# Performance work log

Hardware: AMD Instinct MI355X
Metric: run time of the kernel (lower is better)

The kernel has to match this reference:

```python
"""One inference step of a 1-layer hybrid streaming encoder (parallel head groups, Hymba-style).

Per layer: adaLN(c)-modulated RMSNorm -> ONE combined input projection whose columns are split between
  * forgetting-attention heads (FoX): q, k, v (8 heads x 64) and 8 per-head forget-gate logits
  * a short gated convolution group (LFM2 style): gates B, C and input u (512 channels = 8 groups x 64)
Each group's output is RMS-normalised, the two are concatenated and mapped by ONE output projection,
then an adaLN-gated residual add; then an adaLN-modulated squared-ReLU MLP; final adaLN RMSNorm.

Inputs:
  x_prompt (BATCH, SEQ, D_MODEL), x_sample (DEC_BATCH, DEC_SEQ, D_MODEL)
  cache_k, cache_v (DEPTH, DEC_BATCH, PAST_LEN, N_ATT_HEADS, HEAD_DIM)
  cache_logf       (DEPTH, DEC_BATCH, PAST_LEN, N_ATT_HEADS)   per-row log forget values
  cache_conv       (DEPTH, DEC_BATCH, CONV_WIDTH-1, CONV_DIM)  last conv input rows
  c_prompt (BATCH, D_MODEL), c_sample (DEC_BATCH, D_MODEL)      conditioning vectors
  weights (leading DEPTH axis for per-layer arrays)
Returns the tuple:
  (y_prompt (BATCH, SEQ, D_MODEL), y_sample (DEC_BATCH, DEC_SEQ, D_MODEL),
   new_k_prompt (DEPTH, BATCH, SEQ, H, HD), new_v_prompt (DEPTH, BATCH, SEQ, H, HD),
   new_logf_prompt (DEPTH, BATCH, SEQ, H), new_conv_prompt (DEPTH, BATCH, CONV_WIDTH-1, CONV_DIM),
   new_k_sample (DEPTH, DEC_BATCH, DEC_SEQ, H, HD), new_v_sample (DEPTH, DEC_BATCH, DEC_SEQ, H, HD),
   new_logf_sample (DEPTH, DEC_BATCH, DEC_SEQ, H), new_conv_sample (DEPTH, DEC_BATCH, CONV_WIDTH-1, CONV_DIM))
"""
import jax, jax.numpy as jnp
from jax import lax

D_MODEL = 1024
BATCH = 16
SEQ = 4096
DEPTH = 1
DEC_BATCH = 8
DEC_SEQ = 16
PAST_LEN = 4096

N_ATT_HEADS = 8
HEAD_DIM = 64
ATT_DIM = N_ATT_HEADS * HEAD_DIM
N_CONV_GROUPS = 8
CONV_DIM = N_CONV_GROUPS * HEAD_DIM
CONV_WIDTH = 3
D_FF = 4 * D_MODEL
Q_BLOCK = 128
NORM_EPS = 1e-6
PROJ_DIM = 3 * ATT_DIM + N_ATT_HEADS + 3 * CONV_DIM
ATT_SCALE = HEAD_DIM ** -0.5


def rmsnorm(x, g):
    xf = x.astype(jnp.float32)
    y = xf * lax.rsqrt(jnp.mean(xf * xf, axis=-1, keepdims=True) + NORM_EPS)
    return (y * g.astype(jnp.float32)).astype(x.dtype)


def modulate(h, shift, scale):
    return h * (1 + scale[:, None, :]) + shift[:, None, :]


def to_heads(t):
    return t.reshape(t.shape[:-1] + (N_ATT_HEADS, HEAD_DIM))


def mix_inputs(h, w_in, b_f):
    p = h @ w_in
    cuts = [ATT_DIM, 2 * ATT_DIM, 3 * ATT_DIM, 3 * ATT_DIM + N_ATT_HEADS,
            3 * ATT_DIM + N_ATT_HEADS + CONV_DIM, 3 * ATT_DIM + N_ATT_HEADS + 2 * CONV_DIM]
    q, k, v, fl, bg, cg, u = jnp.split(p, cuts, axis=-1)
    logf = jax.nn.log_sigmoid(fl.astype(jnp.float32) + b_f.astype(jnp.float32))
    return to_heads(q), to_heads(k), to_heads(v), logf, bg, cg * u


def fox_prompt(q, k, v, logf):
    B, S = q.shape[0], q.shape[1]
    nb = S // Q_BLOCK
    F = jnp.cumsum(logf, axis=1)
    Fk = F.transpose(0, 2, 1)[:, :, None, :]
    qb = q.reshape(B, nb, Q_BLOCK, N_ATT_HEADS, HEAD_DIM).transpose(1, 0, 2, 3, 4)
    Fqb = F.reshape(B, nb, Q_BLOCK, N_ATT_HEADS).transpose(1, 0, 3, 2)
    kpos = jnp.arange(S)

    def block(args):
        qi, fqi, bi = args
        s = jnp.einsum('bqhd,bkhd->bhqk', qi, k, preferred_element_type=jnp.float32) * ATT_SCALE
        s = s + fqi[..., None] - Fk
        qpos = bi * Q_BLOCK + jnp.arange(Q_BLOCK)
        s = jnp.where(kpos[None, :] <= qpos[:, None], s, -jnp.inf)
        p = jax.nn.softmax(s, axis=-1)
        return jnp.einsum('bhqk,bkhd->bqhd', p.astype(v.dtype), v)

    o = lax.map(block, (qb, Fqb, jnp.arange(nb)))
    return o.transpose(1, 0, 2, 3, 4).reshape(B, S, ATT_DIM)


def fox_sample(q, k, v, logf, ck, cv, clogf):
    B, T = q.shape[0], q.shape[1]
    P = ck.shape[1]
    k_all = jnp.concatenate([ck.astype(k.dtype), k], axis=1)
    v_all = jnp.concatenate([cv.astype(v.dtype), v], axis=1)
    F = jnp.cumsum(jnp.concatenate([clogf.astype(jnp.float32), logf], axis=1), axis=1)
    Fq = F[:, P:].transpose(0, 2, 1)[..., None]
    Fk = F.transpose(0, 2, 1)[:, :, None, :]
    s = jnp.einsum('bqhd,bkhd->bhqk', q, k_all, preferred_element_type=jnp.float32) * ATT_SCALE
    s = s + Fq - Fk
    mask = jnp.arange(P + T)[None, :] <= (P + jnp.arange(T))[:, None]
    s = jnp.where(mask, s, -jnp.inf)
    p = jax.nn.softmax(s, axis=-1)
    o = jnp.einsum('bhqk,bkhd->bqhd', p.astype(v_all.dtype), v_all)
    return o.reshape(B, T, ATT_DIM)


def short_conv(u, prev, w_conv):
    ue = jnp.concatenate([prev.astype(u.dtype), u], axis=1)
    y = lax.conv_general_dilated(ue, w_conv[:, None, :].astype(u.dtype), window_strides=(1,),
                                 padding='VALID', dimension_numbers=('NWC', 'WIO', 'NWC'),
                                 feature_group_count=CONV_DIM)
    return y, ue[:, -(CONV_WIDTH - 1):]


def run_layer(x, c, w_ada, b_ada, g1, g2, w_in, b_f, w_conv, g_att, g_conv, w_out, w_up, w_down,
              attend, conv_prev):
    sh1, sc1, gt1, sh2, sc2, gt2 = jnp.split(jax.nn.silu(c) @ w_ada + b_ada, 6, axis=-1)
    h = modulate(rmsnorm(x, g1), sh1, sc1)
    q, k, v, logf, bg, u = mix_inputs(h, w_in, b_f)
    att = attend(q, k, v, logf)
    cv, conv_state = short_conv(u, conv_prev, w_conv)
    merged = jnp.concatenate([rmsnorm(att, g_att), rmsnorm(bg * cv, g_conv)], axis=-1)
    x = x + gt1[:, None, :] * (merged @ w_out)
    h = modulate(rmsnorm(x, g2), sh2, sc2)
    x = x + gt2[:, None, :] * (jnp.square(jax.nn.relu(h @ w_up)) @ w_down)
    return x, k, v, logf, conv_state


def setup_inputs(seed: int = 0) -> dict:
    key = jax.random.key(seed)
    ks = jax.random.split(key, 24)

    def nrm(k, shape, scale=1.0):
        return jax.random.normal(k, shape, jnp.float32) * scale

    return {
        'x_prompt': nrm(ks[0], (BATCH, SEQ, D_MODEL)),
        'x_sample': nrm(ks[1], (DEC_BATCH, DEC_SEQ, D_MODEL)),
        'cache_k': nrm(ks[2], (DEPTH, DEC_BATCH, PAST_LEN, N_ATT_HEADS, HEAD_DIM)),
        'cache_v': nrm(ks[3], (DEPTH, DEC_BATCH, PAST_LEN, N_ATT_HEADS, HEAD_DIM)),
        'cache_logf': jax.nn.log_sigmoid(3.0 + nrm(ks[4], (DEPTH, DEC_BATCH, PAST_LEN, N_ATT_HEADS))),
        'cache_conv': nrm(ks[5], (DEPTH, DEC_BATCH, CONV_WIDTH - 1, CONV_DIM), 0.5),
        'c_prompt': nrm(ks[6], (BATCH, D_MODEL)),
        'c_sample': nrm(ks[7], (DEC_BATCH, D_MODEL)),
        'w_ada': nrm(ks[8], (DEPTH, D_MODEL, 6 * D_MODEL), 0.2 * D_MODEL ** -0.5),
        'b_ada': nrm(ks[9], (DEPTH, 6 * D_MODEL), 0.01),
        'g_norm1': 1.0 + nrm(ks[10], (DEPTH, D_MODEL), 0.05),
        'g_norm2': 1.0 + nrm(ks[11], (DEPTH, D_MODEL), 0.05),
        'w_in': nrm(ks[12], (DEPTH, D_MODEL, PROJ_DIM), D_MODEL ** -0.5),
        'b_f': 3.0 + nrm(ks[13], (DEPTH, N_ATT_HEADS), 0.5),
        'w_conv': nrm(ks[14], (DEPTH, CONV_WIDTH, CONV_DIM), CONV_WIDTH ** -0.5),
        'g_attn_out': 1.0 + nrm(ks[15], (DEPTH, ATT_DIM), 0.05),
        'g_conv_out': 1.0 + nrm(ks[16], (DEPTH, CONV_DIM), 0.05),
        'w_out': nrm(ks[17], (DEPTH, D_MODEL, D_MODEL), D_MODEL ** -0.5),
        'w_up': nrm(ks[18], (DEPTH, D_MODEL, D_FF), D_MODEL ** -0.5),
        'w_down': nrm(ks[19], (DEPTH, D_FF, D_MODEL), D_FF ** -0.5),
        'w_ada_final': nrm(ks[20], (D_MODEL, 2 * D_MODEL), 0.2 * D_MODEL ** -0.5),
        'b_ada_final': nrm(ks[21], (2 * D_MODEL,), 0.01),
        'g_final': 1.0 + nrm(ks[22], (D_MODEL,), 0.05),
    }


def reference(x_prompt, x_sample, cache_k, cache_v, cache_logf, cache_conv, c_prompt, c_sample,
              w_ada, b_ada, g_norm1, g_norm2, w_in, b_f, w_conv, g_attn_out, g_conv_out, w_out,
              w_up, w_down, w_ada_final, b_ada_final, g_final):
    xp, xs = x_prompt, x_sample
    kp, vp, lp, cp = [], [], [], []
    ksl, vsl, lsl, csl = [], [], [], []
    for l in range(DEPTH):
        lw = (w_ada[l], b_ada[l], g_norm1[l], g_norm2[l], w_in[l], b_f[l], w_conv[l],
              g_attn_out[l], g_conv_out[l], w_out[l], w_up[l], w_down[l])
        prev0 = jnp.zeros((xp.shape[0], CONV_WIDTH - 1, CONV_DIM), xp.dtype)
        xp, k1, v1, f1, s1 = run_layer(xp, c_prompt, *lw, fox_prompt, prev0)
        ck, cv, cf = cache_k[l], cache_v[l], cache_logf[l]
        attend_s = lambda q, k, v, f, ck=ck, cv=cv, cf=cf: fox_sample(q, k, v, f, ck, cv, cf)
        xs, k2, v2, f2, s2 = run_layer(xs, c_sample, *lw, attend_s, cache_conv[l])
        kp.append(k1); vp.append(v1); lp.append(f1); cp.append(s1)
        ksl.append(k2); vsl.append(v2); lsl.append(f2); csl.append(s2)

    def final(x, c):
        sh, sc = jnp.split(jax.nn.silu(c) @ w_ada_final + b_ada_final, 2, axis=-1)
        return modulate(rmsnorm(x, g_final), sh, sc)

    y_prompt = final(xp, c_prompt)
    y_sample = final(xs, c_sample)
    return (y_prompt, y_sample,
            jnp.stack(kp), jnp.stack(vp), jnp.stack(lp), jnp.stack(cp),
            jnp.stack(ksl), jnp.stack(vsl), jnp.stack(lsl), jnp.stack(csl))
```

## Files before the change

kernel.hip:

```cpp
#include <hip/hip_runtime.h>
#include <hip/hip_cooperative_groups.h>
#include <cstdio>
#include <cstdint>
#include <cmath>
namespace cg = cooperative_groups;

constexpr int MP = 65536;
constexpr int MS = 128;
constexpr int MPAD = 65792;
constexpr int DMODEL = 1024, FFD = 4096, NIN = 3072, PROJ = 3080;
constexpr float NORM_EPS = 1e-6f;
constexpr float LOG2E = 1.4426950408889634f;
constexpr float QSCALE = 0.125f * 1.4426950408889634f;
constexpr size_t O_YP = 0, O_YS = 67108864, O_KP = 67239936, O_VP = 100794368, O_LP = 134348800, O_CP = 134873088,
                 O_KS = 134889472, O_VS = 134955008, O_LS = 135020544, O_CS = 135021568;
constexpr size_t MiB = 1u << 20;
constexpr size_t WS_WIN = 0, WS_WOUT = 6 * MiB, WS_WUP = 8 * MiB, WS_WDN = 16 * MiB;
constexpr size_t WS_MOD = 24 * MiB, WS_MODF = 24 * MiB + 640 * 1024, WS_GM2 = 24 * MiB + 896 * 1024, WS_BU = 25 * MiB;
constexpr size_t WS_SST = 25 * MiB + 512 * 1024;
constexpr size_t WS_FS = 26 * MiB, WS_FSS = 28 * MiB, WS_PART = 30 * MiB, WS_SS = 32 * MiB;
constexpr size_t WS_R1 = 40 * MiB;
constexpr size_t R1_XN = WS_R1, R1_Q = WS_R1 + (size_t)MPAD * 2048;
constexpr size_t BUF512 = (size_t)MPAD * 512;
constexpr size_t WS_X1 = WS_R1 + 514 * MiB;
// ... 201 lines not shown
        PG8_STAGE(PG8_SB(0, 0), cB, voffB); PG8_STAGE(PG8_SA(0, 0), cA, voffA); PG8_STAGE(PG8_SB(0, 1), cB + hstep, voffB); PG8_STAGE(PG8_SA(0, 1), cA + hstep, voffA);
        if (wr == 1) PG8_BAR;
        PG8_WAIT_V(4); PG8_BAR;
        PG8_STAGE(PG8_SB(1, 0), cB + kstep, voffB); PG8_STAGE(PG8_SA(1, 0), cA + kstep, voffA); PG8_STAGE(PG8_SB(1, 1), cB + hstep + kstep, voffB);
        PG8_WAIT_V(6); PG8_BAR;
    }
    for (;;) {
        const bool has_next = S.next(ui + 1, nxt);
        const char* nA = has_next ? (const char*)g.A + (size_t)nxt.pm * tstep : cA; const char* nB = has_next ? (const char*)g.Bt + (size_t)nxt.pn * tstep : cB;
        for (int t = 0; t < nt; t += 2) {
            const bool last = (t == nt - 2);
            const char* a1 = cA + (size_t)(t + 1) * kstep;
            const char* a2 = last ? nA : cA + (size_t)(t + 2) * kstep; const char* b2 = last ? nB : cB + (size_t)(t + 2) * kstep;
            const char* a3 = a2 + kstep; const char* b3 = b2 + kstep;
            if (last && has_next) S.a_ready(nxt);
            if constexpr (SP2) {
            PG8_LDB(B0, 0, 0); PG8_LDB(B1, 0, 1); PG8_SCHED; PG8_LDA(At, 0, 0); PG8_STAGE(PG8_SA(1, 1), a1 + hstep, voffA);
            PG8_WAIT_V(8); PG8_WAIT_L(0); PG8_BAR; PG8_MMA(0, 0, At, B0); PG8_MMA(0, 1, At, B1); PG8_BAR; PG8_SCHED;
            PG8_LDA(At, 0, 1); PG8_STAGE(PG8_SB(0, 0), b2, voffB); PG8_STAGE(PG8_SB(0, 1), b2 + hstep, voffB); PG8_STAGE(PG8_SA(0, 0), a2, voffA);
            PG8_WAIT_V(8); PG8_WAIT_L(0); PG8_BAR; PG8_MMA(1, 0, At, B0); PG8_MMA(1, 1, At, B1); PG8_BAR; PG8_SCHED;
            PG8_LDB(B0, 1, 0); PG8_LDB(B1, 1, 1); PG8_SCHED; PG8_LDA(At, 1, 0); PG8_STAGE(PG8_SA(0, 1), a2 + hstep, voffA);
            PG8_WAIT_V(8); PG8_WAIT_L(0); PG8_BAR; PG8_MMA(0, 0, At, B0); PG8_MMA(0, 1, At, B1); PG8_BAR; PG8_SCHED;
            PG8_LDA(At, 1, 1); PG8_STAGE(PG8_SB(1, 0), b3, voffB); PG8_STAGE(PG8_SB(1, 1), b3 + hstep, voffB); PG8_STAGE(PG8_SA(1, 0), a3, voffA);
            PG8_WAIT_V(8); PG8_WAIT_L(0); PG8_BAR; PG8_MMA(1, 0, At, B0); PG8_MMA(1, 1, At, B1); PG8_BAR; PG8_SCHED;
            } else {
            PG8_LDB(B0, 0, 0); PG8_SCHED; PG8_LDA(At, 0, 0); PG8_STAGE(PG8_SA(1, 1), a1 + hstep, voffA);
            PG8_WAIT_L(8); PG8_BAR; PG8_WAIT_L(0); PG8_MMA(0, 0, At, B0); PG8_BAR; PG8_SCHED;
            PG8_LDB(B1, 0, 1); PG8_STAGE(PG8_SB(0, 0), b2, voffB);
            PG8_BAR; PG8_WAIT_L(0); PG8_MMA(0, 1, At, B1); PG8_BAR;
            PG8_LDA(At, 0, 1); PG8_STAGE(PG8_SA(0, 0), a2, voffA);
            PG8_BAR; PG8_WAIT_L(0); PG8_MMA(1, 0, At, B0); PG8_BAR; PG8_SCHED;
            PG8_STAGE(PG8_SB(0, 1), b2 + hstep, voffB);
            PG8_WAIT_V(6); PG8_BAR; PG8_MMA(1, 1, At, B1); PG8_BAR;
            PG8_LDB(B0, 1, 0); PG8_SCHED; PG8_LDA(At, 1, 0); PG8_STAGE(PG8_SA(0, 1), a2 + hstep, voffA);
            PG8_WAIT_L(8); PG8_BAR; PG8_WAIT_L(0); PG8_MMA(0, 0, At, B0); PG8_BAR; PG8_SCHED;
            PG8_LDB(B1, 1, 1); PG8_STAGE(PG8_SB(1, 0), b3, voffB);
            PG8_BAR; PG8_WAIT_L(0); PG8_MMA(0, 1, At, B1); PG8_BAR;
            PG8_LDA(At, 1, 1); PG8_STAGE(PG8_SA(1, 0), a3, voffA);
            PG8_BAR; PG8_WAIT_L(0); PG8_MMA(1, 0, At, B0); PG8_BAR; PG8_SCHED;
            PG8_STAGE(PG8_SB(1, 1), b3 + hstep, voffB);
            PG8_WAIT_V(6); PG8_BAR; PG8_MMA(1, 1, At, B1); PG8_BAR;
            }
        }
        if constexpr (ALIGN_EPI) { if (wr == 0) PG8_BAR; }
        if constexpr (!Epi::AFTER_DRAIN) { E(acc, cur, wr, wc, fr, fq); S.done(cur); }
        if (!has_next) break;
#pragma unroll
        for (int a = 0; a < 2; ++a)
#pragma unroll
            for (int b = 0; b < 2; ++b)
#pragma unroll
                for (int m = 0; m < 4; ++m)
#pragma unroll
                    for (int n = 0; n < 2; ++n) acc[a][b][m][n] = (f32x4){0.f, 0.f, 0.f, 0.f};
        cur = nxt; cA = nA; cB = nB; ++ui;
        if constexpr (ALIGN_EPI) { if (wr == 1) PG8_BAR; }
    }
    PG8_WAIT_V(0);
    if constexpr (!ALIGN_EPI) { if (wr == 0) PG8_BAR; }
    PG8_BAR;
    if constexpr (Epi::AFTER_DRAIN) { E.fused(acc, cur, wr, wc, fr, fq, lds, wid, lane); S.done(cur); }
#undef PG8_SA
#undef PG8_SB
#undef PG8_STAGE
#undef PG8_LDA
#undef PG8_LDB
#undef PG8_MMA
#undef PG8_WAIT_V
#undef PG8_WAIT_L
#undef PG8_BAR
#undef PG8_SCHED
}
}

#define LAS __attribute__((address_space(3)))
typedef unsigned short bf16;
typedef float f32x4 __attribute__((ext_vector_type(4)));
typedef unsigned u32x4 __attribute__((ext_vector_type(4)));
typedef unsigned u32x2 __attribute__((ext_vector_type(2)));
typedef short bf16x8 __attribute__((ext_vector_type(8)));
typedef short s16x4 __attribute__((ext_vector_type(4)));
typedef float f32x16 __attribute__((ext_vector_type(16)));
#define LDS_WAIT() asm volatile("s_waitcnt lgkmcnt(0)" ::: "memory")
__device__ __forceinline__ float wave_sum(float v) {
#pragma unroll
    for (int o = 1; o < 64; o <<= 1) v += __shfl_xor(v, o);
    return v;
}
__device__ __forceinline__ float wave_max(float v) {
#pragma unroll
    for (int o = 1; o < 64; o <<= 1) v = fmaxf(v, __shfl_xor(v, o));
    return v;
}
__device__ __forceinline__ float bf2f(unsigned b) { return __uint_as_float(b << 16); }
__device__ __forceinline__ unsigned f2bf(float f) { unsigned u = __float_as_uint(f); return (u + 0x7fffu + ((u >> 16) & 1u)) >> 16; }
__device__ __forceinline__ unsigned pk2(float lo, float hi) { return pg8::cvt_pk_bf16(lo, hi); }
__device__ __forceinline__ void unpack8(const u32x4 w, float (&v)[8]) {
    v[0] = bf2f(w.x & 0xffffu); v[1] = __uint_as_float(w.x & 0xffff0000u); v[2] = bf2f(w.y & 0xffffu); v[3] = __uint_as_float(w.y & 0xffff0000u);
    v[4] = bf2f(w.z & 0xffffu); v[5] = __uint_as_float(w.z & 0xffff0000u); v[6] = bf2f(w.w & 0xffffu); v[7] = __uint_as_float(w.w & 0xffff0000u);
}
__device__ __forceinline__ u32x4 pack8f(const float (&v)[8]) { u32x4 w; w.x = pk2(v[0], v[1]); w.y = pk2(v[2], v[3]); w.z = pk2(v[4], v[5]); w.w = pk2(v[6], v[7]); return w; }

struct Args { const float* in[23]; float* out; unsigned char* ws; };
enum { I_XP = 0, I_XS, I_CK, I_CV, I_CLF, I_CCONV, I_CP, I_CS, I_WADA, I_BADA, I_G1, I_G2, I_WIN, I_BF, I_WCONV, I_GATT, I_GCONV, I_WOUT, I_WUP, I_WDN, I_WADAF, I_BADAF, I_GF };

constexpr int NWAVES = 8, NTHR = 512;
constexpr int RING_BYTES = 131072, LDS_BYTES = 147456;

__device__ __forceinline__ void gemv24_group(const LAS float* A, LAS float* red, const float* W, int pitch, int col0, const float* bias, float* out, int opitch, int tid) {
    const int c = tid & 31, kg = tid >> 5;
    float acc[24];
#pragma unroll
    for (int r = 0; r < 24; ++r) acc[r] = 0.f;
    const float* wp = W + (size_t)(kg * 64) * pitch + col0 + c;
    const LAS float* ap = A + kg * 64;
#pragma unroll 2
    for (int k4 = 0; k4 < 16; ++k4) {
        const float w0 = wp[0], w1 = wp[pitch], w2 = wp[2 * (size_t)pitch], w3 = wp[3 * (size_t)pitch]; wp += 4 * (size_t)pitch;
#pragma unroll
        for (int r = 0; r < 24; ++r) { const f32x4 a = *(const LAS f32x4*)(ap + r * 1024 + k4 * 4); acc[r] += (a[0] * w0 + a[1] * w1) + (a[2] * w2 + a[3] * w3); }
    }
#pragma unroll
    for (int r = 0; r < 24; ++r) acc[r] += __shfl_xor(acc[r], 32);
    const int wid = tid >> 6, lane = tid & 63;
    if (lane < 32) {
#pragma unroll
        for (int r = 0; r < 24; ++r) red[(wid * 24 + r) * 32 + c] = acc[r];
    }
    __syncthreads();
    for (int o = tid; o < 768; o += NTHR) {
        const int r = o >> 5, cc = o & 31; float s = 0.f;
#pragma unroll
        for (int w = 0; w < 8; ++w) s += red[(w * 24 + r) * 32 + cc];
        if (bias) s += bias[col0 + cc];
        out[(size_t)r * opitch + col0 + cc] = s;
    }
    __syncthreads();
}

__device__ __forceinline__ void transpose_item(const float* W, int pitch, int K, bf16* WT, int k0, int nsrc0, int ndst0, LAS float* scr, int lane) {
#pragma unroll 8
    for (int i = 0; i < 32; ++i) { const int kk = 2 * i + (lane >> 5); scr[kk * 33 + (lane & 31)] = W[(size_t)(k0 + kk) * pitch + nsrc0 + (lane & 31)]; }
    LDS_WAIT(); asm volatile("" ::: "memory");
    const int c = lane & 7;
#pragma unroll
    for (int j = 0; j < 4; ++j) { const int n = (lane >> 3) + 8 * j; const LAS float* s = scr + (8 * c) * 33 + n;
        u32x4 o; o.x = pk2(s[0 * 33], s[1 * 33]); o.y = pk2(s[2 * 33], s[3 * 33]); o.z = pk2(s[4 * 33], s[5 * 33]); o.w = pk2(s[6 * 33], s[7 * 33]);
        *(u32x4*)(WT + (size_t)(ndst0 + n) * K + k0 + 8 * c) = o; }
    LDS_WAIT(); asm volatile("" ::: "memory");
}

namespace att {
constexpr int SEQ = 4096, D = 64, DM = 512, QB = 256, QBLK = 32, KVBLK = 64, NW = 8;
constexpr int SLOTB = 8192;
constexpr int NSLOT = 3;
constexpr int LDS_K = 0, LDS_V = NSLOT * SLOTB, LDS_WS = 2 * NSLOT * SLOTB, LDS_OST = LDS_WS + 2048, LDS_F = LDS_OST + NW * 4096, LDS_END = LDS_F + 16384;
static_assert(LDS_END <= RING_BYTES, "attention LDS");
__device__ __forceinline__ int crow(int r, int hi) { return (r & 3) + 8 * (r >> 2) + 4 * hi; }
__device__ __forceinline__ void cmask(f32x16& p0, f32x16& p1, int jb, int qrel, int hi) {
    const float NEG = -INFINITY; const int kb = 64 * jb + 4 * hi;
#pragma unroll
    for (int r = 0; r < 16; ++r) { const int kv = kb + (r & 3) + 8 * (r >> 2); if (kv > qrel) p0[r] = NEG; if (kv + 32 > qrel) p1[r] = NEG; }
}
__device__ __forceinline__ void glds16(const void* gsrc, unsigned lds_dst) { unsigned keep;
    asm volatile("s_mov_b32 %0, m0\n\ts_mov_b32 m0, %2\n\ts_nop 0\n\tglobal_load_lds_dwordx4 %1, off\n\ts_mov_b32 m0, %0" : "=&s"(keep) : "v"(gsrc), "s"(lds_dst) : "memory"); }
__device__ __forceinline__ float max3f(float a, float b, float c) { return fmaxf(fmaxf(a, b), c); }
__device__ __forceinline__ float rowmax(const f32x16& p0, const f32x16& p1) {
    float a = max3f(p0[0], p0[1], p1[0]), b = max3f(p0[2], p0[3], p1[1]); a = max3f(a, p1[2], p1[3]);
#pragma unroll
    for (int r = 4; r < 16; r += 4) { a = max3f(a, p0[r], p0[r + 1]); b = max3f(b, p0[r + 2], p0[r + 3]); a = max3f(a, p1[r], p1[r + 1]); b = max3f(b, p1[r + 2], p1[r + 3]); }
    const float m = fmaxf(a, b);
    auto rr = __builtin_amdgcn_permlane32_swap(__float_as_uint(m), __float_as_uint(m), false, false);
    return fmaxf(__uint_as_float(rr[0]), __uint_as_float(rr[1]));
}
// ... 276 lines not shown
    float v[8]; float run = 0.f;
#pragma unroll
    for (int i = 0; i < 8; ++i) { run += src[(size_t)(tid * 8 + i) * 8]; v[i] = run; }
    float inc = run;
#pragma unroll
    for (int o = 1; o < 64; o <<= 1) { const float t = __shfl_up(inc, o); if (lane >= o) inc += t; }
    if (lane == 63) sm[wid] = inc;
    __syncthreads();
    float off = inc - run;
    for (int w = 0; w < wid; ++w) off += sm[w];
    float* dst = smp ? (float*)(a.ws + WS_FSS) + (size_t)s * 4112 : (float*)(a.ws + WS_FS) + (size_t)s * 4096;
#pragma unroll
    for (int i = 0; i < 8; ++i) dst[tid * 8 + i] = (off + v[i]) * LOG2E;
    if (smp && tid == NTHR - 1) {
        float r2 = off + v[7];
        for (int i = 0; i < 16; ++i) { r2 += a.out[O_LS + (size_t)(b * 16 + i) * 8 + h]; dst[4096 + i] = r2 * LOG2E; }
    }
    __syncthreads();
}

__device__ __forceinline__ f32x4 thin_gemm(const bf16* A, int lda, const bf16* Bt, int ldb, int kbeg, int klen, int n0, int wave, int lane) {
    const int fr = lane & 15, fq = lane >> 4;
    const bf16* ap = A + (size_t)(16 * wave + fr) * lda + kbeg + 8 * fq;
    const bf16* bp = Bt + (size_t)(n0 + fr) * ldb + kbeg + 8 * fq;
    f32x4 acc0 = {0.f, 0.f, 0.f, 0.f}, acc1 = {0.f, 0.f, 0.f, 0.f};
#pragma unroll 4
    for (int k = 0; k < klen; k += 64) {
        const bf16x8 a0 = *(const bf16x8*)(ap + k), b0 = *(const bf16x8*)(bp + k), a1 = *(const bf16x8*)(ap + k + 32), b1 = *(const bf16x8*)(bp + k + 32);
        acc0 = __builtin_amdgcn_mfma_f32_16x16x32_bf16(b0, a0, acc0, 0, 0, 0);
        acc1 = __builtin_amdgcn_mfma_f32_16x16x32_bf16(b1, a1, acc1, 0, 0, 0);
    }
    return acc0 + acc1;
}

#ifndef REP_GEMM
#define REP_GEMM 1
#endif
__global__ void __launch_bounds__(NTHR, 2) hymba_fwd(Args a) {
    extern __shared__ __attribute__((aligned(16))) unsigned char lds_raw[];
    LAS unsigned char* lds = (LAS unsigned char*)lds_raw;
    cg::grid_group grid = cg::this_grid();
    const int tid = threadIdx.x, lane = tid & 63; const int wave = __builtin_amdgcn_readfirstlane(tid >> 6);
    const int G = gridDim.x, bx = blockIdx.x;
    const int vcu = (G % 8 == 0) ? (bx % 8) * (G / 8) + bx / 8 : bx;
    const int gw = vcu * NWAVES + wave, NGW = G * NWAVES;
    unsigned char* ws = a.ws;
    float* mod = (float*)(ws + WS_MOD); float* modf = (float*)(ws + WS_MODF); float* gm2 = (float*)(ws + WS_GM2); float* BU = (float*)(ws + WS_BU);
    bf16* Win_t = (bf16*)(ws + WS_WIN); bf16* Wout_t = (bf16*)(ws + WS_WOUT); bf16* Wup_t = (bf16*)(ws + WS_WUP); bf16* Wdn_t = (bf16*)(ws + WS_WDN);
    bf16* XN = (bf16*)(ws + R1_XN); bf16* QB = (bf16*)(ws + R1_Q); bf16* Hb = (bf16*)(ws + WS_R1);
    float* SST = (float*)(ws + WS_SST);
    float* X1 = (float*)(ws + WS_X1); bf16* A2 = (bf16*)(ws + WS_A2); float* SS = (float*)(ws + WS_SS);

    {
        LAS float* A = (LAS float*)lds; LAS float* red = (LAS float*)(lds + 98304);
        for (int i = tid; i < 24 * 1024; i += NTHR) { const int r = i >> 10, k = i & 1023; const float c = (r < 16) ? a.in[I_CP][r * 1024 + k] : a.in[I_CS][(r - 16) * 1024 + k]; A[i] = c / (1.f + __expf(-c)); }
        __syncthreads();
        for (int grp = bx; grp < 256; grp += G) {
            const int col = grp * 32;
            if (col < 6144) gemv24_group(A, red, a.in[I_WADA], 6144, col, a.in[I_BADA], mod, 6144, tid);
            else gemv24_group(A, red, a.in[I_WADAF], 2048, col - 6144, a.in[I_BADAF], modf, 2048, tid);
        }
        __syncthreads();
    }
    {
        LAS float* scr = (LAS float*)(lds + wave * 16384);
        constexpr int I_IN = 16 * 96, I_OUT = 16 * 32, I_UP = 16 * 128, I_DN = 64 * 32, NITEMS = I_IN + I_OUT + I_UP + I_DN;
        for (int it = gw; it < NITEMS; it += NGW) {
            int r = it;
            if (r < I_IN) { const int kb = r / 96, nb = r % 96; transpose_item(a.in[I_WIN], PROJ, 1024, Win_t, 64 * kb, 32 * nb + (nb >= 48 ? 8 : 0), 32 * nb, scr, lane); continue; } r -= I_IN;
            if (r < I_OUT) { const int kb = r / 32, nb = r % 32; transpose_item(a.in[I_WOUT], 1024, 1024, Wout_t, 64 * kb, 32 * nb, 32 * nb, scr, lane); continue; } r -= I_OUT;
            if (r < I_UP) { const int kb = r / 128, nb = r % 128; transpose_item(a.in[I_WUP], 4096, 1024, Wup_t, 64 * kb, 32 * nb, 32 * nb, scr, lane); continue; } r -= I_UP;
            { const int kb = r / 32, nb = r % 32; transpose_item(a.in[I_WDN], 1024, 4096, Wdn_t, 64 * kb, 32 * nb, 32 * nb, scr, lane); }
        }
    }
    grid.sync();
    {
        LAS float* WfT = (LAS float*)lds;
        for (int i = tid; i < 8192; i += NTHR) { const int hh = i & 7, k = i >> 3; WfT[hh * 1024 + k] = a.in[I_WIN][(size_t)k * PROJ + 1536 + hh]; }
        for (int i = bx * NTHR + tid; i < 24 * 1024; i += G * NTHR) { const int r = i >> 10, k = i & 1023; gm2[i] = a.in[I_G2][k] * (1.f + mod[(size_t)r * 6144 + 4096 + k]); }
        __syncthreads();
        f32x4 g1v[4];
#pragma unroll
        for (int j = 0; j < 4; ++j) g1v[j] = ((const f32x4*)a.in[I_G1])[lane + 64 * j];
        for (int row = gw; row < MPAD; row += NGW) {
            u32x2* xo = (u32x2*)(XN + (size_t)row * 1024) + lane;
            if (row >= MP + MS) {
#pragma unroll
                for (int j = 0; j < 4; ++j) xo[64 * j] = (u32x2){0u, 0u};
                continue;
            }
            const float* xr = (row < MP) ? a.in[I_XP] + (size_t)row * 1024 : a.in[I_XS] + (size_t)(row - MP) * 1024;
            const int mr = (row < MP) ? (row >> 12) : 16 + ((row - MP) >> 4);
            const f32x4* x4 = (const f32x4*)xr + lane; const f32x4* sh4 = (const f32x4*)(mod + (size_t)mr * 6144) + lane; const f32x4* sc4 = (const f32x4*)(mod + (size_t)mr * 6144 + 1024) + lane;
            f32x4 v[4]; float ss = 0.f;
#pragma unroll
            for (int j = 0; j < 4; ++j) { v[j] = x4[64 * j]; ss += (v[j][0] * v[j][0] + v[j][1] * v[j][1]) + (v[j][2] * v[j][2] + v[j][3] * v[j][3]); }
            const float rstd = 1.0f / sqrtf(wave_sum(ss) * (1.0f / 1024.0f) + NORM_EPS);
            float fl[8];
#pragma unroll
            for (int hh = 0; hh < 8; ++hh) fl[hh] = 0.f;
#pragma unroll
            for (int j = 0; j < 4; ++j) {
                const f32x4 hv = (v[j] * rstd) * g1v[j] * (sc4[64 * j] + 1.0f) + sh4[64 * j];
                xo[64 * j] = (u32x2){pk2(hv[0], hv[1]), pk2(hv[2], hv[3])};
#pragma unroll
                for (int hh = 0; hh < 8; ++hh) { const f32x4 w = *(const LAS f32x4*)(WfT + hh * 1024 + 4 * lane + 256 * j); fl[hh] += (hv[0] * w[0] + hv[1] * w[1]) + (hv[2] * w[2] + hv[3] * w[3]); }
            }
            float z = 0.f;
#pragma unroll
            for (int hh = 0; hh < 8; ++hh) { const float t = wave_sum(fl[hh]); z = (lane == hh) ? t : z; }
            if (lane < 8) {
                z += a.in[I_BF][lane];
                const float lf = fminf(z, 0.f) - log1pf(__expf(-fabsf(z)));
                if (row < MP) a.out[O_LP + (size_t)row * 8 + lane] = lf; else a.out[O_LS + (size_t)(row - MP) * 8 + lane] = lf;
            }
        }
    }
    grid.sync();
    {
        for (int seq = bx; seq < 192; seq += G) scan_seq(seq, a, (LAS float*)lds);
        __syncthreads();
        for (int slab = vcu; slab < NIN / 16; slab += G) {
            const int n0 = slab * 16, fr = lane & 15, fq = lane >> 4;
            const f32x4 acc = thin_gemm(XN + (size_t)MP * 1024, 1024, Win_t, 1024, 0, 1024, n0, wave, lane);
            const int c = n0 + 4 * fq, t = c >> 9, cc = c & 511, row = 16 * wave + fr;
            const f32x4 v = acc * ((t == 0) ? QSCALE : 1.f);
            *(u32x2*)(QB + (size_t)t * BUF512 + (size_t)(MP + row) * 512 + cc) = (u32x2){pk2(v[0], v[1]), pk2(v[2], v[3])};
            if (t == 1) *(f32x4*)(a.out + O_KS + (size_t)row * 512 + cc) = v;
            if (t == 2) *(f32x4*)(a.out + O_VS + (size_t)row * 512 + cc) = v;
        }
        pg8::Gemm g{XN, Win_t, MP, NIN, 1024}; pg8::StaticOrder S; S.init(MP, NIN, G, bx);
        pg8::EpiIn E{QB, a.out};
        for (int rep_ = 0; rep_ < REP_GEMM; ++rep_) pg8::gemm_phase<pg8::EpiIn, pg8::StaticOrder, true, true>(lds, g, S, E);
    }
    grid.sync();
    {
        const bf16* Qp = QB; const bf16* Kp = QB + BUF512; const bf16* Vp = QB + 2 * BUF512;
        for (int u = vcu; u < 256; u += G) attn_sample_unit(u >> 5, (u >> 2) & 7, u & 3, a, (LAS char*)lds);
#ifndef REP_ATT
#define REP_ATT 1
#endif
        for (int rep_ = 0; rep_ < REP_ATT; ++rep_)
        for (int u = vcu; u < 2048; u += G) {
            const int c = u & 255, i = u >> 8; const int bh = c >> 1, par = c & 1;
            const int k = 7 - i;
            const int qb = par ? ((k & 1) ? 4 * (k >> 1) + 2 : 4 * (k >> 1) + 1) : ((k & 1) ? 4 * (k >> 1) + 3 : 4 * (k >> 1));
            att::attn_unit(bh >> 3, bh & 7, qb, Qp, Kp, Vp, A2, (const float*)(ws + WS_FS) + (size_t)bh * 4096, (LAS char*)lds);
        }
    }
    grid.sync();
    {
        {
            LAS float* A = (LAS float*)lds; LAS float* red = (LAS float*)(lds + 98304);
            if (bx < 128) {
                for (int i = tid; i < 24 * 1024; i += NTHR) { const int r = i >> 10, k = i & 1023; A[i] = mod[(size_t)r * 6144 + 3072 + k]; }
                __syncthreads();
                for (int grp = bx; grp < 128; grp += G) gemv24_group(A, red, a.in[I_WUP], 4096, grp * 32, nullptr, BU, 4096, tid);
            }
        }
        const bf16* Ob = A2; const bf16* BGb = QB + 3 * BUF512; const bf16* CGb = QB + 4 * BUF512; const bf16* Ub = QB + 5 * BUF512;
        bf16* MG = XN;
        const int c0 = 8 * lane;
        float gatt[8], gconv[8], w0[8], w1[8], w2[8];
#pragma unroll
        for (int j = 0; j < 8; ++j) { gatt[j] = a.in[I_GATT][c0 + j]; gconv[j] = a.in[I_GCONV][c0 + j]; w0[j] = a.in[I_WCONV][c0 + j]; w1[j] = a.in[I_WCONV][512 + c0 + j]; w2[j] = a.in[I_WCONV][1024 + c0 + j]; }
        for (int run = gw; run < 2048 + 8; run += NGW) {
            const bool smp = run >= 2048; const int bs = run - 2048;
            const int row0 = smp ? MP + bs * 16 : run * 32; const int nrows = smp ? 16 : 32;
            float um2[8], um1[8];
            if (smp) {
#pragma unroll
                for (int j = 0; j < 8; ++j) { um2[j] = a.in[I_CCONV][(size_t)(bs * 2) * 512 + c0 + j]; um1[j] = a.in[I_CCONV][(size_t)(bs * 2 + 1) * 512 + c0 + j]; }
            } else if ((row0 & 4095) == 0) {
#pragma unroll
                for (int j = 0; j < 8; ++j) { um2[j] = 0.f; um1[j] = 0.f; }
            } else {
                float ca[8], ua[8];
                unpack8(*(const u32x4*)(CGb + (size_t)(row0 - 2) * 512 + c0), ca); unpack8(*(const u32x4*)(Ub + (size_t)(row0 - 2) * 512 + c0), ua);
#pragma unroll
                for (int j = 0; j < 8; ++j) um2[j] = ca[j] * ua[j];
                unpack8(*(const u32x4*)(CGb + (size_t)(row0 - 1) * 512 + c0), ca); unpack8(*(const u32x4*)(Ub + (size_t)(row0 - 1) * 512 + c0), ua);
#pragma unroll
                for (int j = 0; j < 8; ++j) um1[j] = ca[j] * ua[j];
            }
            for (int rr = 0; rr < nrows; ++rr) {
                const int row = row0 + rr;
                float at[8];
                if (!smp) unpack8(*(const u32x4*)(Ob + (size_t)row * 512 + c0), at);
                else {
                    const int hh = lane >> 3, d0 = (lane & 7) * 8;
                    const float* pp = (const float*)(ws + WS_PART) + ((size_t)((bs * 8 + hh) * 4) * 16 + rr) * 66;
                    float M = -1e30f;
#pragma unroll
                    for (int sp = 0; sp < 4; ++sp) M = fmaxf(M, pp[(size_t)sp * 16 * 66 + 64]);
                    float L = 0.f;
#pragma unroll
                    for (int j = 0; j < 8; ++j) at[j] = 0.f;
#pragma unroll
                    for (int sp = 0; sp < 4; ++sp) { const float* q = pp + (size_t)sp * 16 * 66; const float f = __builtin_amdgcn_exp2f(q[64] - M); L += q[65] * f;
#pragma unroll
                        for (int j = 0; j < 8; ++j) at[j] += q[d0 + j] * f; }
                    const float rl = 1.0f / L;
#pragma unroll
                    for (int j = 0; j < 8; ++j) at[j] *= rl;
                }
                float ss = 0.f;
#pragma unroll
                for (int j = 0; j < 8; ++j) ss += at[j] * at[j];
                const float ra = 1.0f / sqrtf(wave_sum(ss) * (1.0f / 512.0f) + NORM_EPS);
#pragma unroll
                for (int j = 0; j < 8; ++j) at[j] = at[j] * ra * gatt[j];
                *(u32x4*)(MG + (size_t)row * 1024 + c0) = pack8f(at);
                float bgv[8], ca[8], ua[8], u8[8], y[8];
                unpack8(*(const u32x4*)(BGb + (size_t)row * 512 + c0), bgv); unpack8(*(const u32x4*)(CGb + (size_t)row * 512 + c0), ca); unpack8(*(const u32x4*)(Ub + (size_t)row * 512 + c0), ua);
                float s2 = 0.f;
#pragma unroll
                for (int j = 0; j < 8; ++j) { u8[j] = ca[j] * ua[j]; y[j] = bgv[j] * (w0[j] * um2[j] + w1[j] * um1[j] + w2[j] * u8[j]); s2 += y[j] * y[j]; }
                const float rc = 1.0f / sqrtf(wave_sum(s2) * (1.0f / 512.0f) + NORM_EPS);
#pragma unroll
                for (int j = 0; j < 8; ++j) y[j] = y[j] * rc * gconv[j];
                *(u32x4*)(MG + (size_t)row * 1024 + 512 + c0) = pack8f(y);
                if (!smp) { const int t = row & 4095; if (t >= 4094) { float* co = a.out + O_CP + (size_t)((row >> 12) * 2 + (t - 4094)) * 512 + c0;
#pragma unroll
                        for (int j = 0; j < 8; ++j) co[j] = u8[j]; } }
                else if (rr >= 14) { float* co = a.out + O_CS + (size_t)(bs * 2 + (rr - 14)) * 512 + c0;
#pragma unroll
                        for (int j = 0; j < 8; ++j) co[j] = u8[j]; }
#pragma unroll
                for (int j = 0; j < 8; ++j) { um2[j] = um1[j]; um1[j] = u8[j]; }
            }
        }
    }
    grid.sync();
    {
        for (int slab = vcu; slab < 64; slab += G) {
            const int n0 = slab * 16, fr = lane & 15, fq = lane >> 4;
            const f32x4 acc = thin_gemm(XN + (size_t)MP * 1024, 1024, Wout_t, 1024, 0, 1024, n0, wave, lane);
            const int c = n0 + 4 * fq, row = 16 * wave + fr, mr = 16 + wave;
            const f32x4 xv = *(const f32x4*)(a.in[I_XS] + (size_t)row * 1024 + c), gt = *(const f32x4*)(mod + (size_t)mr * 6144 + 2048 + c), gm = *(const f32x4*)(gm2 + (size_t)mr * 1024 + c);
            const f32x4 r0 = xv + gt * acc;
            *(f32x4*)(X1 + (size_t)(MP + row) * 1024 + c) = r0;
            const f32x4 am = r0 * gm;
            *(u32x2*)(A2 + (size_t)(MP + row) * 1024 + c) = (u32x2){pk2(am[0], am[1]), pk2(am[2], am[3])};
            float s = (r0[0] * r0[0] + r0[1] * r0[1]) + (r0[2] * r0[2] + r0[3] * r0[3]);
            s += __shfl_xor(s, 16); s += __shfl_xor(s, 32);
            if (fq == 0) SST[row * 64 + slab] = s;
        }
        pg8::Gemm g{XN, Wout_t, MP, 1024, 1024}; pg8::StaticOrder S; S.init(MP, 1024, G, bx);
        pg8::EpiOut E{a.in[I_XP], mod, gm2, X1, A2, SS};
        for (int rep_ = 0; rep_ < REP_GEMM; ++rep_) pg8::gemm_phase<pg8::EpiOut, pg8::StaticOrder, true, true>(lds, g, S, E);
    }
    grid.sync();
    {
        for (int slab = vcu; slab < 256; slab += G) {
            const int n0 = slab * 16, fr = lane & 15, fq = lane >> 4;
            const int row = 16 * wave + fr, mr = 16 + wave;
            const f32x4* sp = (const f32x4*)(SST + row * 64 + 16 * fq);
            const f32x4 s4 = (sp[0] + sp[1]) + (sp[2] + sp[3]);
            float s = (s4[0] + s4[1]) + (s4[2] + s4[3]);
            s += __shfl_xor(s, 16); s += __shfl_xor(s, 32);
            const float rstd = 1.0f / sqrtf(s * (1.0f / 1024.0f) + NORM_EPS);
            const f32x4 acc = thin_gemm(A2 + (size_t)MP * 1024, 1024, Wup_t, 1024, 0, 1024, n0, wave, lane);
            const int c = n0 + 4 * fq;
            f32x4 v = acc * rstd + *(const f32x4*)(BU + (size_t)mr * 4096 + c);
#pragma unroll
            for (int j = 0; j < 4; ++j) { const float q = fmaxf(v[j], 0.f); v[j] = q * q; }
            *(u32x2*)(Hb + (size_t)(MP + row) * 4096 + c) = (u32x2){pk2(v[0], v[1]), pk2(v[2], v[3])};
        }
        pg8::Gemm g{A2, Wup_t, MP, FFD, 1024}; pg8::StaticOrder S; S.init(MP, FFD, G, bx);
        pg8::EpiUp E{SS, BU, Hb, (LAS float*)(lds + RING_BYTES)};
        for (int rep_ = 0; rep_ < REP_GEMM; ++rep_) pg8::gemm_phase<pg8::EpiUp, pg8::StaticOrder, true, true>(lds, g, S, E);
    }
    grid.sync();
    {
        for (int slab = vcu; slab < 256; slab += G) {
            const int n0 = (slab & 63) * 16, ks = slab >> 6, fr = lane & 15, fq = lane >> 4;
            const f32x4 acc = thin_gemm(Hb + (size_t)MP * 4096, 4096, Wdn_t, 4096, ks * 1024, 1024, n0, wave, lane);
            const int c = n0 + 4 * fq, row = 16 * wave + fr, mr = 16 + wave;
            const f32x4 gt = *(const f32x4*)(mod + (size_t)mr * 6144 + 5120 + c);
            float* xo = X1 + (size_t)(MP + row) * 1024 + c;
#pragma unroll
            for (int j = 0; j < 4; ++j) atomicAdd(xo + j, gt[j] * acc[j]);
        }
        pg8::Gemm g{Hb, Wdn_t, MP, 1024, FFD}; pg8::StaticOrder S; S.init(MP, 1024, G, bx);
        pg8::EpiDown E{mod, X1};
        pg8::gemm_phase<pg8::EpiDown, pg8::StaticOrder, true, true>(lds, g, S, E);
    }
    grid.sync();
    {
        f32x4 gfv[4];
#pragma unroll
        for (int j = 0; j < 4; ++j) gfv[j] = ((const f32x4*)a.in[I_GF])[lane + 64 * j];
        for (int row = gw; row < MP + MS; row += NGW) {
            const int mr = (row < MP) ? (row >> 12) : 16 + ((row - MP) >> 4);
            const f32x4* x4 = (const f32x4*)(X1 + (size_t)row * 1024) + lane;
            const f32x4* sh4 = (const f32x4*)(modf + (size_t)mr * 2048) + lane; const f32x4* sc4 = (const f32x4*)(modf + (size_t)mr * 2048 + 1024) + lane;
            f32x4* yo = (f32x4*)((row < MP) ? a.out + O_YP + (size_t)row * 1024 : a.out + O_YS + (size_t)(row - MP) * 1024) + lane;
            f32x4 v[4]; float ss = 0.f;
#pragma unroll
            for (int j = 0; j < 4; ++j) { v[j] = x4[64 * j]; ss += (v[j][0] * v[j][0] + v[j][1] * v[j][1]) + (v[j][2] * v[j][2] + v[j][3] * v[j][3]); }
            const float rstd = 1.0f / sqrtf(wave_sum(ss) * (1.0f / 1024.0f) + NORM_EPS);
#pragma unroll
            for (int j = 0; j < 4; ++j) yo[64 * j] = (v[j] * rstd) * gfv[j] * (sc4[64 * j] + 1.0f) + sh4[64 * j];
        }
    }
}

extern "C" void kernel_launch(void* const* d_in, const int* in_sizes, int n_in, void* d_out, int out_size, void* d_ws, size_t ws_size, hipStream_t stream) {
    static int grid = 0;
    if (grid == 0) {
        if (n_in != 23 || ws_size < WS_END) { fprintf(stderr, "kernel_launch: expected 23 inputs and >= %zu bytes of workspace; got %d, %zu\n", (size_t)WS_END, n_in, ws_size); grid = -1; return; }
        int dev = 0, cus = 0, per_cu = 0;
        hipGetDevice(&dev); hipDeviceGetAttribute(&cus, hipDeviceAttributeMultiprocessorCount, dev);
        hipFuncSetAttribute((const void*)hymba_fwd, hipFuncAttributeMaxDynamicSharedMemorySize, LDS_BYTES);
        hipOccupancyMaxActiveBlocksPerMultiprocessor(&per_cu, (const void*)hymba_fwd, NTHR, LDS_BYTES);
        if (per_cu < 1) { fprintf(stderr, "kernel_launch: occupancy query says %d blocks per CU\n", per_cu); per_cu = 1; }
        if (per_cu > 1) per_cu = 1;
        grid = cus * per_cu;
        (void)hipGetLastError();
    }
    if (grid < 0) return;
    Args a{};
    for (int i = 0; i < 23; ++i) a.in[i] = (const float*)d_in[i];
    a.out = (float*)d_out; a.ws = (unsigned char*)d_ws;
    void* params[] = {&a};
    hipError_t e = hipLaunchCooperativeKernel((const void*)hymba_fwd, dim3(grid), dim3(NTHR), params, LDS_BYTES, stream);
    if (e != hipSuccess) fprintf(stderr, "cooperative launch failed: %s (grid %d)\n", hipGetErrorString(e), grid);
}
```

Before: 2.899 ms.

## Prefetch next row in row-wise phases and use DPP/permlane wave reductions

Replaces shuffle-based wave_sum/wave_max with DPP row ops plus permlane16/32 swaps, which avoid LDS-routed shuffles. Software-pipelines the adaLN-norm phase, the conv/norm phase and the final norm phase so that the next row's global loads are issued before the current row is computed. Padding-row zeroing moves into its own loop. The aim is to hide memory latency in these bandwidth-bound row loops, at the cost of higher register pressure.

```diff
diff --git a/kernel.hip b/kernel.hip
--- a/kernel.hip
+++ b/kernel.hip
@@ -307,14 +307,17 @@
 typedef short s16x4 __attribute__((ext_vector_type(4)));
 typedef float f32x16 __attribute__((ext_vector_type(16)));
 #define LDS_WAIT() asm volatile("s_waitcnt lgkmcnt(0)" ::: "memory")
+#define DPPF(v, ctrl) __int_as_float(__builtin_amdgcn_update_dpp(0, __float_as_int(v), ctrl, 0xF, 0xF, true))
 __device__ __forceinline__ float wave_sum(float v) {
-#pragma unroll
-    for (int o = 1; o < 64; o <<= 1) v += __shfl_xor(v, o);
+    v += DPPF(v, 0xB1); v += DPPF(v, 0x4E); v += DPPF(v, 0x141); v += DPPF(v, 0x140);
+    { auto rr = __builtin_amdgcn_permlane16_swap(__float_as_uint(v), __float_as_uint(v), false, false); v = __uint_as_float(rr[0]) + __uint_as_float(rr[1]); }
+    { auto rr = __builtin_amdgcn_permlane32_swap(__float_as_uint(v), __float_as_uint(v), false, false); v = __uint_as_float(rr[0]) + __uint_as_float(rr[1]); }
     return v;
 }
 __device__ __forceinline__ float wave_max(float v) {
-#pragma unroll
-    for (int o = 1; o < 64; o <<= 1) v = fmaxf(v, __shfl_xor(v, o));
+    v = fmaxf(v, DPPF(v, 0xB1)); v = fmaxf(v, DPPF(v, 0x4E)); v = fmaxf(v, DPPF(v, 0x141)); v = fmaxf(v, DPPF(v, 0x140));
+    { auto rr = __builtin_amdgcn_permlane16_swap(__float_as_uint(v), __float_as_uint(v), false, false); v = fmaxf(__uint_as_float(rr[0]), __uint_as_float(rr[1])); }
+    { auto rr = __builtin_amdgcn_permlane32_swap(__float_as_uint(v), __float_as_uint(v), false, false); v = fmaxf(__uint_as_float(rr[0]), __uint_as_float(rr[1])); }
     return v;
 }
 __device__ __forceinline__ float bf2f(unsigned b) { return __uint_as_float(b << 16); }
@@ -757,26 +760,31 @@
         f32x4 g1v[4];
 #pragma unroll
         for (int j = 0; j < 4; ++j) g1v[j] = ((const f32x4*)a.in[I_G1])[lane + 64 * j];
-        for (int row = gw; row < MPAD; row += NGW) {
+        for (int row = MP + MS + gw; row < MPAD; row += NGW) { u32x2* xo = (u32x2*)(XN + (size_t)row * 1024) + lane;
+#pragma unroll
+            for (int j = 0; j < 4; ++j) xo[64 * j] = (u32x2){0u, 0u}; }
+        f32x4 cx[4], csc[4], csh[4];
+#define P0C_LOAD(row_, X, SC, SH) do { const int r_ = (row_); const float* xr_ = (r_ < MP) ? a.in[I_XP] + (size_t)r_ * 1024 : a.in[I_XS] + (size_t)(r_ - MP) * 1024; \
+            const int mr_ = (r_ < MP) ? (r_ >> 12) : 16 + ((r_ - MP) >> 4); const f32x4* x4_ = (const f32x4*)xr_ + lane; \
+            const f32x4* sh4_ = (const f32x4*)(mod + (size_t)mr_ * 6144) + lane; const f32x4* sc4_ = (const f32x4*)(mod + (size_t)mr_ * 6144 + 1024) + lane; \
+            _Pragma("unroll") for (int j = 0; j < 4; ++j) { X[j] = x4_[64 * j]; SC[j] = sc4_[64 * j]; SH[j] = sh4_[64 * j]; } } while (0)
+        int row = gw;
+        if (row < MP + MS) P0C_LOAD(row, cx, csc, csh);
+        while (row < MP + MS) {
+            const int nrow = row + NGW;
+            f32x4 nx[4], nsc[4], nsh[4];
+            if (nrow < MP + MS) P0C_LOAD(nrow, nx, nsc, nsh);
             u32x2* xo = (u32x2*)(XN + (size_t)row * 1024) + lane;
-            if (row >= MP + MS) {
-#pragma unroll
-                for (int j = 0; j < 4; ++j) xo[64 * j] = (u32x2){0u, 0u};
-                continue;
-            }
-            const float* xr = (row < MP) ? a.in[I_XP] + (size_t)row * 1024 : a.in[I_XS] + (size_t)(row - MP) * 1024;
-            const int mr = (row < MP) ? (row >> 12) : 16 + ((row - MP) >> 4);
-            const f32x4* x4 = (const f32x4*)xr + lane; const f32x4* sh4 = (const f32x4*)(mod + (size_t)mr * 6144) + lane; const f32x4* sc4 = (const f32x4*)(mod + (size_t)mr * 6144 + 1024) + lane;
-            f32x4 v[4]; float ss = 0.f;
-#pragma unroll
-            for (int j = 0; j < 4; ++j) { v[j] = x4[64 * j]; ss += (v[j][0] * v[j][0] + v[j][1] * v[j][1]) + (v[j][2] * v[j][2] + v[j][3] * v[j][3]); }
+            float ss = 0.f;
+#pragma unroll
+            for (int j = 0; j < 4; ++j) ss += (cx[j][0] * cx[j][0] + cx[j][1] * cx[j][1]) + (cx[j][2] * cx[j][2] + cx[j][3] * cx[j][3]);
             const float rstd = 1.0f / sqrtf(wave_sum(ss) * (1.0f / 1024.0f) + NORM_EPS);
             float fl[8];
 #pragma unroll
             for (int hh = 0; hh < 8; ++hh) fl[hh] = 0.f;
 #pragma unroll
             for (int j = 0; j < 4; ++j) {
-                const f32x4 hv = (v[j] * rstd) * g1v[j] * (sc4[64 * j] + 1.0f) + sh4[64 * j];
+                const f32x4 hv = (cx[j] * rstd) * g1v[j] * (csc[j] + 1.0f) + csh[j];
                 xo[64 * j] = (u32x2){pk2(hv[0], hv[1]), pk2(hv[2], hv[3])};
 #pragma unroll
                 for (int hh = 0; hh < 8; ++hh) { const f32x4 w = *(const LAS f32x4*)(WfT + hh * 1024 + 4 * lane + 256 * j); fl[hh] += (hv[0] * w[0] + hv[1] * w[1]) + (hv[2] * w[2] + hv[3] * w[3]); }
@@ -789,7 +797,11 @@
                 const float lf = fminf(z, 0.f) - log1pf(__expf(-fabsf(z)));
                 if (row < MP) a.out[O_LP + (size_t)row * 8 + lane] = lf; else a.out[O_LS + (size_t)(row - MP) * 8 + lane] = lf;
             }
-        }
+#pragma unroll
+            for (int j = 0; j < 4; ++j) { cx[j] = nx[j]; csc[j] = nsc[j]; csh[j] = nsh[j]; }
+            row = nrow;
+        }
+#undef P0C_LOAD
     }
     grid.sync();
     {
@@ -858,10 +870,18 @@
 #pragma unroll
                 for (int j = 0; j < 8; ++j) um1[j] = ca[j] * ua[j];
             }
+            u32x4 cO, cB, cC, cU;
+            cO = smp ? (u32x4){0u, 0u, 0u, 0u} : *(const u32x4*)(Ob + (size_t)row0 * 512 + c0);
+            cB = *(const u32x4*)(BGb + (size_t)row0 * 512 + c0); cC = *(const u32x4*)(CGb + (size_t)row0 * 512 + c0); cU = *(const u32x4*)(Ub + (size_t)row0 * 512 + c0);
             for (int rr = 0; rr < nrows; ++rr) {
                 const int row = row0 + rr;
+                u32x4 nO = cO, nB = cB, nC = cC, nU = cU;
+                if (rr + 1 < nrows) {
+                    if (!smp) nO = *(const u32x4*)(Ob + (size_t)(row + 1) * 512 + c0);
+                    nB = *(const u32x4*)(BGb + (size_t)(row + 1) * 512 + c0); nC = *(const u32x4*)(CGb + (size_t)(row + 1) * 512 + c0); nU = *(const u32x4*)(Ub + (size_t)(row + 1) * 512 + c0);
+                }
                 float at[8];
-                if (!smp) unpack8(*(const u32x4*)(Ob + (size_t)row * 512 + c0), at);
+                if (!smp) unpack8(cO, at);
                 else {
                     const int hh = lane >> 3, d0 = (lane & 7) * 8;
                     const float* pp = (const float*)(ws + WS_PART) + ((size_t)((bs * 8 + hh) * 4) * 16 + rr) * 66;
@@ -887,7 +907,7 @@
                 for (int j = 0; j < 8; ++j) at[j] = at[j] * ra * gatt[j];
                 *(u32x4*)(MG + (size_t)row * 1024 + c0) = pack8f(at);
                 float bgv[8], ca[8], ua[8], u8[8], y[8];
-                unpack8(*(const u32x4*)(BGb + (size_t)row * 512 + c0), bgv); unpack8(*(const u32x4*)(CGb + (size_t)row * 512 + c0), ca); unpack8(*(const u32x4*)(Ub + (size_t)row * 512 + c0), ua);
+                unpack8(cB, bgv); unpack8(cC, ca); unpack8(cU, ua);
                 float s2 = 0.f;
 #pragma unroll
                 for (int j = 0; j < 8; ++j) { u8[j] = ca[j] * ua[j]; y[j] = bgv[j] * (w0[j] * um2[j] + w1[j] * um1[j] + w2[j] * u8[j]); s2 += y[j] * y[j]; }
@@ -903,6 +923,7 @@
                         for (int j = 0; j < 8; ++j) co[j] = u8[j]; }
 #pragma unroll
                 for (int j = 0; j < 8; ++j) { um2[j] = um1[j]; um1[j] = u8[j]; }
+                cO = nO; cB = nB; cC = nC; cU = nU;
             }
         }
     }
@@ -966,18 +987,28 @@
         f32x4 gfv[4];
 #pragma unroll
         for (int j = 0; j < 4; ++j) gfv[j] = ((const f32x4*)a.in[I_GF])[lane + 64 * j];
-        for (int row = gw; row < MP + MS; row += NGW) {
-            const int mr = (row < MP) ? (row >> 12) : 16 + ((row - MP) >> 4);
-            const f32x4* x4 = (const f32x4*)(X1 + (size_t)row * 1024) + lane;
-            const f32x4* sh4 = (const f32x4*)(modf + (size_t)mr * 2048) + lane; const f32x4* sc4 = (const f32x4*)(modf + (size_t)mr * 2048 + 1024) + lane;
+        f32x4 cx[4], csc[4], csh[4];
+#define P7_LOAD(row_, X, SC, SH) do { const int r_ = (row_); const int mr_ = (r_ < MP) ? (r_ >> 12) : 16 + ((r_ - MP) >> 4); const f32x4* x4_ = (const f32x4*)(X1 + (size_t)r_ * 1024) + lane; \
+            const f32x4* sh4_ = (const f32x4*)(modf + (size_t)mr_ * 2048) + lane; const f32x4* sc4_ = (const f32x4*)(modf + (size_t)mr_ * 2048 + 1024) + lane; \
+            _Pragma("unroll") for (int j = 0; j < 4; ++j) { X[j] = x4_[64 * j]; SC[j] = sc4_[64 * j]; SH[j] = sh4_[64 * j]; } } while (0)
+        int row = gw;
+        if (row < MP + MS) P7_LOAD(row, cx, csc, csh);
+        while (row < MP + MS) {
+            const int nrow = row + NGW;
+            f32x4 nx[4], nsc[4], nsh[4];
+            if (nrow < MP + MS) P7_LOAD(nrow, nx, nsc, nsh);
             f32x4* yo = (f32x4*)((row < MP) ? a.out + O_YP + (size_t)row * 1024 : a.out + O_YS + (size_t)(row - MP) * 1024) + lane;
-            f32x4 v[4]; float ss = 0.f;
-#pragma unroll
-            for (int j = 0; j < 4; ++j) { v[j] = x4[64 * j]; ss += (v[j][0] * v[j][0] + v[j][1] * v[j][1]) + (v[j][2] * v[j][2] + v[j][3] * v[j][3]); }
+            float ss = 0.f;
+#pragma unroll
+            for (int j = 0; j < 4; ++j) ss += (cx[j][0] * cx[j][0] + cx[j][1] * cx[j][1]) + (cx[j][2] * cx[j][2] + cx[j][3] * cx[j][3]);
             const float rstd = 1.0f / sqrtf(wave_sum(ss) * (1.0f / 1024.0f) + NORM_EPS);
 #pragma unroll
-            for (int j = 0; j < 4; ++j) yo[64 * j] = (v[j] * rstd) * gfv[j] * (sc4[64 * j] + 1.0f) + sh4[64 * j];
-        }
+            for (int j = 0; j < 4; ++j) yo[64 * j] = (cx[j] * rstd) * gfv[j] * (csc[j] + 1.0f) + csh[j];
+#pragma unroll
+            for (int j = 0; j < 4; ++j) { cx[j] = nx[j]; csc[j] = nsc[j]; csh[j] = nsh[j]; }
+            row = nrow;
+        }
+#undef P7_LOAD
     }
 }
 
```

After: 2.845 ms. About the same (-1.9%).
